# Optimization experiments

Measured on AMD Instinct MI355X. Metric: run time of the kernel, lower is better.

## Reference

```python
"""Hybrid decoder trunk: 2 interleaved layers (Jamba / Qwen3-Next style), mixer = layer % 2.

Layer 0: sliding-window (128) grouped-query attention with learned per-head sinks,
         ALiBi distance penalty and per-head QK RMS-norm, in banded 128-query blocks.
Layer 1: HGRN2 gated linear recurrence with state expansion (per-head 128x128 state),
         forget gate with learned layer-dependent lower bound, chunkwise form, output gate.
Every layer: mixer sub-layer then squared-ReLU MLP, each pre-RMSNorm + adaLN shift/scale/gate
from a per-sequence conditioning vector c.

Inputs : x (BATCH, SEQ, D_MODEL) f32, c (BATCH, D_MODEL) f32, plus parameters.
Output : (BATCH, SEQ, D_MODEL)
"""
import math
import jax, jax.numpy as jnp
from jax import lax

D_MODEL = 2048
BATCH = 1
SEQ = 8192
DEPTH = 2

N_MIXERS = 2
N_ATTN = (DEPTH + 1) // 2
N_HGRN = DEPTH // 2

ATTN_HEAD_DIM = 64
ATTN_HEADS = D_MODEL // ATTN_HEAD_DIM
ATTN_KV_HEADS = ATTN_HEADS // 8
ATTN_GROUP = ATTN_HEADS // ATTN_KV_HEADS
WINDOW = 128
BLOCK = 128
ATTN_Q_DIM = ATTN_HEADS * ATTN_HEAD_DIM
ATTN_KV_DIM = ATTN_KV_HEADS * ATTN_HEAD_DIM
ATTN_IN_DIM = ATTN_Q_DIM + 2 * ATTN_KV_DIM
ATTN_SCALE = 1.0 / math.sqrt(ATTN_HEAD_DIM)

HGRN_EXPAND = 128
HGRN_HEADS = D_MODEL // HGRN_EXPAND
HGRN_DK = HGRN_EXPAND
HGRN_DV = D_MODEL // HGRN_HEADS
HGRN_FDIM = HGRN_HEADS * HGRN_DK
HGRN_IDIM = HGRN_HEADS * HGRN_DV
HGRN_IN_DIM = 2 * HGRN_FDIM + 2 * HGRN_IDIM
HGRN_SCALE = 1.0 / math.sqrt(HGRN_DK)
CHUNK = 64

D_FF = 4 * D_MODEL
N_MOD = 6
EPS = 1e-6


def rms_norm(x, gain):
    xf = x.astype(jnp.float32)
    y = xf * lax.rsqrt(jnp.mean(xf * xf, axis=-1, keepdims=True) + EPS)
    return (y * gain.astype(jnp.float32)).astype(x.dtype)


def modulate(h, shift, scale):
    return h * (1.0 + scale[:, None, :]) + shift[:, None, :]


def alibi_slopes(n_heads):
    return jnp.exp2(-8.0 * jnp.arange(1, n_heads + 1, dtype=jnp.float32) / n_heads)


def swa_sink_attention(h, w_in, w_out, q_gain, k_gain, sinks):
    B, T, _ = h.shape
    nb = T // BLOCK
    proj = h @ w_in
    q, k, v = jnp.split(proj, [ATTN_Q_DIM, ATTN_Q_DIM + ATTN_KV_DIM], axis=-1)
    q = rms_norm(q.reshape(B, T, ATTN_HEADS, ATTN_HEAD_DIM), q_gain)
    k = rms_norm(k.reshape(B, T, ATTN_KV_HEADS, ATTN_HEAD_DIM), k_gain)
    v = v.reshape(B, T, ATTN_KV_HEADS, ATTN_HEAD_DIM)
    q = q.reshape(B, nb, BLOCK, ATTN_KV_HEADS, ATTN_GROUP, ATTN_HEAD_DIM)

    def band(a):
        ap = jnp.pad(a, ((0, 0), (BLOCK, 0), (0, 0), (0, 0)))
        ap = ap.reshape(B, nb + 1, BLOCK, ATTN_KV_HEADS, ATTN_HEAD_DIM)
        return jnp.concatenate([ap[:, :-1], ap[:, 1:]], axis=2)

    kb, vb = band(k), band(v)
    logits = jnp.einsum('bnqkgd,bnskd->bnkgqs', q, kb,
                        preferred_element_type=jnp.float32) * ATTN_SCALE

    kpos = jnp.arange(2 * BLOCK)
    dist = (jnp.arange(BLOCK) + BLOCK)[:, None] - kpos[None, :]
    in_band = (dist >= 0) & (dist < WINDOW)
    s_abs = (jnp.arange(nb) * BLOCK - BLOCK)[:, None, None] + kpos[None, None, :]
    valid = in_band[None] & (s_abs >= 0)
    slopes = alibi_slopes(ATTN_HEADS).reshape(ATTN_KV_HEADS, ATTN_GROUP)
    alibi = -slopes[:, :, None, None] * jnp.abs(dist).astype(jnp.float32)
    logits = jnp.where(valid[None, :, None, None], logits + alibi, -jnp.inf)

    sink = jnp.broadcast_to(
        sinks.astype(jnp.float32).reshape(1, 1, ATTN_KV_HEADS, ATTN_GROUP, 1, 1),
        logits.shape[:-1] + (1,))
    probs = jax.nn.softmax(jnp.concatenate([logits, sink], axis=-1), axis=-1)[..., :-1]
    out = jnp.einsum('bnkgqs,bnskd->bnqkgd', probs.astype(vb.dtype), vb)
    return out.reshape(B, T, ATTN_Q_DIM) @ w_out


def hgrn2_mixer(h, w_in, w_out, o_gain, lower_bound):
    B, T, _ = h.shape
    nc = T // CHUNK
    proj = (h @ w_in).astype(jnp.float32)
    q, f, v, g = jnp.split(proj, [HGRN_FDIM, 2 * HGRN_FDIM, 2 * HGRN_FDIM + HGRN_IDIM], axis=-1)
    q = jax.nn.silu(q) * HGRN_SCALE
    forget = lower_bound + (1.0 - lower_bound) * jax.nn.sigmoid(f)
    k = 1.0 - forget
    logf = jnp.log(forget)

    def to_chunks(a, d):
        return a.reshape(B, nc, CHUNK, HGRN_HEADS, d)

    q, k, logf = to_chunks(q, HGRN_DK), to_chunks(k, HGRN_DK), to_chunks(logf, HGRN_DK)
    v = to_chunks(v, HGRN_DV)
    b = jnp.cumsum(logf, axis=2)
    piv = b[:, :, CHUNK // 2 - 1:CHUNK // 2]

    causal = jnp.tril(jnp.ones((CHUNK, CHUNK), dtype=bool))
    a = jnp.einsum('bnchd,bnshd->bnhcs', q * jnp.exp(b - piv), k * jnp.exp(piv - b))
    a = jnp.where(causal, a, 0.0)
    o_intra = jnp.einsum('bnhcs,bnshv->bnchv', a, v)

    b_last = b[:, :, -1]
    upd = jnp.einsum('bnshd,bnshv->nbhdv', k * jnp.exp(b_last[:, :, None] - b), v)
    decay = jnp.exp(b_last).transpose(1, 0, 2, 3)

    def step(state, inp):
        dec, u = inp
        return dec[..., None] * state + u, state

    s0 = jnp.zeros((B, HGRN_HEADS, HGRN_DK, HGRN_DV), jnp.float32)
    _, s_before = lax.scan(step, s0, (decay, upd))
    o_inter = jnp.einsum('bnchd,nbhdv->bnchv', q * jnp.exp(b), s_before)

    o = (o_intra + o_inter).reshape(B, T, HGRN_HEADS, HGRN_DV)
    o = rms_norm(o, o_gain) * jax.nn.silu(g).reshape(B, T, HGRN_HEADS, HGRN_DV)
    return o.reshape(B, T, HGRN_IDIM).astype(h.dtype) @ w_out


def squared_relu_mlp(h, w1, w2):
    a = jax.nn.relu(h @ w1)
    return (a * a) @ w2


def setup_inputs(seed: int = 0) -> dict:
    key = jax.random.key(seed)
    ks = jax.random.split(key, 17)
    nrm = jax.random.normal
    f32 = jnp.float32
    x = nrm(ks[0], (BATCH, SEQ, D_MODEL), f32)
    c = nrm(ks[1], (BATCH, D_MODEL), f32)
    mod_w = nrm(ks[2], (DEPTH, D_MODEL, N_MOD * D_MODEL), f32) * (0.5 * D_MODEL ** -0.5)
    mod_b = nrm(ks[3], (DEPTH, N_MOD * D_MODEL), f32) * 0.02
    norm_mix = 1.0 + 0.05 * nrm(ks[4], (DEPTH, D_MODEL), f32)
    norm_mlp = 1.0 + 0.05 * nrm(ks[5], (DEPTH, D_MODEL), f32)
    attn_w_in = nrm(ks[6], (N_ATTN, D_MODEL, ATTN_IN_DIM), f32) * D_MODEL ** -0.5
    attn_w_out = nrm(ks[7], (N_ATTN, ATTN_Q_DIM, D_MODEL), f32) * ATTN_Q_DIM ** -0.5
    attn_q_gain = 1.0 + 0.05 * nrm(ks[8], (N_ATTN, ATTN_HEAD_DIM), f32)
    attn_k_gain = 1.0 + 0.05 * nrm(ks[9], (N_ATTN, ATTN_HEAD_DIM), f32)
    attn_sinks = nrm(ks[10], (N_ATTN, ATTN_HEADS), f32)
    hgrn_w_in = nrm(ks[11], (N_HGRN, D_MODEL, HGRN_IN_DIM), f32) * D_MODEL ** -0.5
    hgrn_w_out = nrm(ks[12], (N_HGRN, HGRN_IDIM, D_MODEL), f32) * HGRN_IDIM ** -0.5
    hgrn_o_gain = 1.0 + 0.05 * nrm(ks[13], (N_HGRN, HGRN_HEADS, HGRN_DV), f32)
    hgrn_lb_logits = 0.5 * nrm(ks[14], (DEPTH, HGRN_FDIM), f32)
    mlp_w1 = nrm(ks[15], (DEPTH, D_MODEL, D_FF), f32) * D_MODEL ** -0.5
    mlp_w2 = nrm(ks[16], (DEPTH, D_FF, D_MODEL), f32) * D_FF ** -0.5
    return {"x": x, "c": c, "mod_w": mod_w, "mod_b": mod_b,
            "norm_mix": norm_mix, "norm_mlp": norm_mlp,
            "attn_w_in": attn_w_in, "attn_w_out": attn_w_out,
            "attn_q_gain": attn_q_gain, "attn_k_gain": attn_k_gain, "attn_sinks": attn_sinks,
            "hgrn_w_in": hgrn_w_in, "hgrn_w_out": hgrn_w_out, "hgrn_o_gain": hgrn_o_gain,
            "hgrn_lb_logits": hgrn_lb_logits, "mlp_w1": mlp_w1, "mlp_w2": mlp_w2}


def reference(x, c, mod_w, mod_b, norm_mix, norm_mlp, attn_w_in, attn_w_out,
              attn_q_gain, attn_k_gain, attn_sinks, hgrn_w_in, hgrn_w_out, hgrn_o_gain,
              hgrn_lb_logits, mlp_w1, mlp_w2):
    lb_p = jax.nn.softmax(hgrn_lb_logits.astype(jnp.float32), axis=0)
    lower_bounds = jnp.cumsum(lb_p, axis=0) - lb_p[0]
    cond = jax.nn.silu(c)
    for i in range(DEPTH):
        mod = cond @ mod_w[i] + mod_b[i]
        sh1, sc1, g1, sh2, sc2, g2 = jnp.split(mod, N_MOD, axis=-1)
        h = modulate(rms_norm(x, norm_mix[i]), sh1, sc1)
        j = i // N_MIXERS
        if i % N_MIXERS == 0:
            y = swa_sink_attention(h, attn_w_in[j], attn_w_out[j], attn_q_gain[j],
                                   attn_k_gain[j], attn_sinks[j])
        else:
            y = hgrn2_mixer(h, hgrn_w_in[j], hgrn_w_out[j], hgrn_o_gain[j], lower_bounds[i])
        x = x + g1[:, None, :] * y
        h = modulate(rms_norm(x, norm_mlp[i]), sh2, sc2)
        x = x + g2[:, None, :] * squared_relu_mlp(h, mlp_w1[i], mlp_w2[i])
    return x
```

## Files before the change

### kernel.hip

```cpp
#include <hip/hip_runtime.h>
#include <hip/hip_cooperative_groups.h>
#include <cstdio>
#include <cstdint>
#include <cmath>
namespace pg8 {
#define PG8_LAS __attribute__((address_space(3)))
typedef unsigned short bf16_t;
typedef short bf16x8 __attribute__((ext_vector_type(8)));
typedef float f32x4 __attribute__((ext_vector_type(4)));
typedef unsigned u32x4 __attribute__((ext_vector_type(4)));
constexpr int BM = 256, BK = 64, HALF = 128, HTB = HALF * BK * 2  , STAGE_BYTES = 8 * HTB, NXCD = 8, WGM = 8;

__host__ __device__ __forceinline__ int lds_byte(int r, int c) { const int st = (r >> 4) * 2 + (c >> 5), rr = r & 15, cc = c & 31, ob = rr * 64 + cc * 2; return st * 1024 + (ob ^ (((ob >> 9) & 1) << 5)); }
__host__ __device__ __forceinline__ void stage_rc(int b, int& R, int& C) { const int st = b / 1024, sb = b % 1024, swz = sb ^ (((sb >> 9) & 1) << 5); R = (st >> 1) * 16 + swz / 64; C = (st & 1) * 32 + (swz % 64) / 2; }
__host__ __device__ __forceinline__ int perm32(int rho) { const int n = rho >> 4, i = rho & 15; return 8 * (i >> 2) + 4 * n + (i & 3); }

struct Unit { int pm, pn; };
struct Gemm { const bf16_t* A; const bf16_t* Bt; int M, N, K; };

struct StaticOrder {
    int nM, nN, nwg, G, c;
    __host__ __device__ void init(int M, int N, int G_, int c_) { nM = M / BM; nN = N / BM; nwg = nM * nN; G = G_; c = c_; }
    __host__ __device__ bool next(int i, Unit& u) const {
        const long L = (long)i * G + c; if (L >= nwg) return false;
// ... 500 lines not shown
        float qgv[16];
#pragma unroll
        for (int e = 0; e < 8; ++e) { qgv[e] = qg[8 * fq + e] * (0.125f * LOG2E); qgv[8 + e] = qg[32 + 8 * fq + e] * (0.125f * LOG2E); }
        float ar[4]; bool m0[4];
#pragma unroll
        for (int r = 0; r < 4; ++r) { ar[r] = slope * (float)(128 + fr - 4 * fq - r); m0[r] = fr < 4 * fq + r; }
        const float s16 = slope * 16.0f;
        for (int mt = 0; mt < 8; ++mt) {
            const int qi = 16 * mt + fr, t_abs = nb * 128 + qi;
            const u32x4 q0 = q0n, q1 = q1n;
            if (mt < 7) { const u32x4* qp = (const u32x4*)(QKV + (size_t)(t_abs + 16) * LDQ + h * 64 + 8 * fq); q0n = qp[0]; q1n = qp[4]; }
            float qf[16]; float ss = 0.f;
#pragma unroll
            for (int e = 0; e < 4; ++e) { qf[2 * e] = bflo(q0[e]); qf[2 * e + 1] = bfhi(q0[e]); qf[8 + 2 * e] = bflo(q1[e]); qf[8 + 2 * e + 1] = bfhi(q1[e]); }
#pragma unroll
            for (int e = 0; e < 16; ++e) ss += qf[e] * qf[e];
            ss += __shfl_xor(ss, 16); ss += __shfl_xor(ss, 32);
            const float rstd = rsqrtf(ss * (1.0f / 64.0f) + EPS);
            u32x4 qa, qb;
#pragma unroll
            for (int e = 0; e < 4; ++e) { qa[e] = cvt_pk_bf16(qf[2 * e] * rstd * qgv[2 * e], qf[2 * e + 1] * rstd * qgv[2 * e + 1]);
                                          qb[e] = cvt_pk_bf16(qf[8 + 2 * e] * rstd * qgv[8 + 2 * e], qf[8 + 2 * e + 1] * rstd * qgv[8 + 2 * e + 1]); }
            const bf16x8 Q0 = as_bf16x8(qa), Q1 = as_bf16x8(qb);
            f32x4 S[10];
#pragma unroll
            for (int jj = 0; jj < 9; ++jj) {
                const LAS bf16_t* kp_ = Ks + (16 * (mt + jj) + fr) * KST + 8 * fq;
                const bf16x8 K0 = *(const LAS bf16x8*)kp_, K1 = *(const LAS bf16x8*)(kp_ + 32);
                f32x4 a = {0.f, 0.f, 0.f, 0.f};
                a = mfma16(K0, Q0, a); a = mfma16(K1, Q1, a); S[jj] = a;
            }
            float mx = sink;
#pragma unroll
            for (int jj = 0; jj < 9; ++jj)
#pragma unroll
                for (int r = 0; r < 4; ++r) {
                    float lg = S[jj][r] - (ar[r] - s16 * (float)jj);
                    if (jj == 0) lg = m0[r] ? lg : -INFINITY;
                    if (jj == 8) lg = m0[r] ? -INFINITY : lg;
                    if (nb == 0) lg = (16 * (mt + jj) + 4 * fq + r >= 128) ? lg : -INFINITY;
                    S[jj][r] = lg; mx = fmaxf(mx, lg);
                }
            mx = fmaxf(mx, __shfl_xor(mx, 16)); mx = fmaxf(mx, __shfl_xor(mx, 32));
            float sum = 0.f;
#pragma unroll
            for (int jj = 0; jj < 9; ++jj)
#pragma unroll
                for (int r = 0; r < 4; ++r) { const float pv = __builtin_amdgcn_exp2f(S[jj][r] - mx); S[jj][r] = pv; sum += pv; }
            S[9] = (f32x4){0.f, 0.f, 0.f, 0.f};
            sum += __shfl_xor(sum, 16); sum += __shfl_xor(sum, 32);
            sum += __builtin_amdgcn_exp2f(sink - mx);
            const float inv = 1.0f / sum;
            f32x4 O[4];
#pragma unroll
            for (int dt = 0; dt < 4; ++dt) O[dt] = (f32x4){0.f, 0.f, 0.f, 0.f};
#pragma unroll
            for (int pp = 0; pp < 5; ++pp) {
                u32x4 pw; pw.x = cvt_pk_bf16(S[2 * pp][0], S[2 * pp][1]); pw.y = cvt_pk_bf16(S[2 * pp][2], S[2 * pp][3]);
                pw.z = cvt_pk_bf16(S[2 * pp + 1][0], S[2 * pp + 1][1]); pw.w = cvt_pk_bf16(S[2 * pp + 1][2], S[2 * pp + 1][3]);
                const bf16x8 P = as_bf16x8(pw);
                const int ka = 16 * (mt + 2 * pp) + 4 * fq;
#pragma unroll
                for (int dt = 0; dt < 4; ++dt) {
                    const LAS bf16_t* vrow = Vt + (16 * dt + fr) * VST + ka;
                    const u32x2 va = *(const LAS u32x2*)vrow, vb = *(const LAS u32x2*)(vrow + 16);
                    u32x4 vw; vw.x = va.x; vw.y = va.y; vw.z = vb.x; vw.w = vb.y;
                    O[dt] = mfma16(as_bf16x8(vw), P, O[dt]);
                }
            }
            bf16_t* orow = ATT + (size_t)t_abs * D + h * 64 + 4 * fq;
#pragma unroll
            for (int dt = 0; dt < 4; ++dt) { u32x2 w; w.x = cvt_pk_bf16(O[dt][0] * inv, O[dt][1] * inv); w.y = cvt_pk_bf16(O[dt][2] * inv, O[dt][3] * inv);
                *(u32x2*)(orow + 16 * dt) = w; }
        }
        __syncthreads();
    }
}

__device__ __forceinline__ void hgrn_h1(LAS unsigned char* lds, const bf16_t* LOGF, const bf16_t* Vh, bf16_t* US, float* DEC) {
    LAS float* B = (LAS float*)lds;
    LAS float* TOT = (LAS float*)(lds + 32768);
    LAS bf16_t* KT = (LAS bf16_t*)(lds + 34816);
    LAS bf16_t* VT = (LAS bf16_t*)(lds + 34816 + 18432);
    const int tid = pg8::opaque_tid(), lane = tid & 63, wid = tid >> 6, fr = lane & 15, fq = lane >> 4;
    const int d = tid & 127, seg = tid >> 7;
    u32x4 pl[2]; bf16_t pv[16];
#define H1_LOAD(unit_) do { const int n_ = (unit_) >> 4, h_ = (unit_) & 15, t0_ = n_ * 64; \
        _Pragma("unroll") for (int i = 0; i < 2; ++i) { const int idx = tid + 512 * i, row = idx >> 4, c8 = idx & 15; pl[i] = *(const u32x4*)(LOGF + (size_t)(t0_ + row) * D + h_ * 128 + 8 * c8); } \
        _Pragma("unroll") for (int i = 0; i < 16; ++i) pv[i] = Vh[(size_t)(t0_ + 16 * seg + i) * D + h_ * 128 + d]; } while (0)
    if ((int)blockIdx.x < 2048) H1_LOAD((int)blockIdx.x);
    for (int unit = blockIdx.x; unit < 2048; unit += gridDim.x) {
        const int n = unit >> 4, h = unit & 15;
#pragma unroll
        for (int i = 0; i < 2; ++i) { const int idx = tid + 512 * i;
            ((LAS f32x4*)B)[2 * idx] = (f32x4){bflo(pl[i].x), bfhi(pl[i].x), bflo(pl[i].y), bfhi(pl[i].y)};
            ((LAS f32x4*)B)[2 * idx + 1] = (f32x4){bflo(pl[i].z), bfhi(pl[i].z), bflo(pl[i].w), bfhi(pl[i].w)}; }
        bf16_t vv[16];
#pragma unroll
        for (int i = 0; i < 16; ++i) vv[i] = pv[i];
        __syncthreads();
        if (unit + (int)gridDim.x < 2048) H1_LOAD(unit + (int)gridDim.x);
        float lf[16], b[16]; float run = 0.f;
#pragma unroll
        for (int i = 0; i < 16; ++i) { lf[i] = B[(16 * seg + i) * 128 + d]; run += lf[i]; b[i] = run; }
        TOT[seg * 128 + d] = run;
        __syncthreads();
        float off = 0.f, tot = 0.f;
#pragma unroll
        for (int s2 = 0; s2 < 4; ++s2) { const float tv = TOT[s2 * 128 + d]; off += (s2 < seg) ? tv : 0.f; tot += tv; }
        u32x4 kw[2], vw[2];
#pragma unroll
        for (int i = 0; i < 16; i += 2) {
            const float k0 = (1.0f - __expf(lf[i])) * __expf(tot - (b[i] + off)), k1 = (1.0f - __expf(lf[i + 1])) * __expf(tot - (b[i + 1] + off));
            kw[i >> 3][(i >> 1) & 3] = cvt_pk_bf16(k0, k1);
            vw[i >> 3][(i >> 1) & 3] = (unsigned)vv[i] | ((unsigned)vv[i + 1] << 16);
        }
        *(LAS u32x4*)(KT + d * 72 + 16 * seg) = kw[0]; *(LAS u32x4*)(KT + d * 72 + 16 * seg + 8) = kw[1];
        *(LAS u32x4*)(VT + d * 72 + 16 * seg) = vw[0]; *(LAS u32x4*)(VT + d * 72 + 16 * seg + 8) = vw[1];
        if (seg == 0) DEC[(size_t)(n * 16 + h) * 128 + d] = __expf(tot);
        __syncthreads();
        const bf16x8 V0 = *(const LAS bf16x8*)(VT + (16 * wid + fr) * 72 + 8 * fq), V1 = *(const LAS bf16x8*)(VT + (16 * wid + fr) * 72 + 8 * fq + 32);
        bf16_t* urow = US + ((size_t)(n * 16 + h) * 128 + 16 * wid + fr) * 128 + 4 * fq;
#pragma unroll
        for (int dt = 0; dt < 8; ++dt) {
            const bf16x8 K0 = *(const LAS bf16x8*)(KT + (16 * dt + fr) * 72 + 8 * fq), K1 = *(const LAS bf16x8*)(KT + (16 * dt + fr) * 72 + 8 * fq + 32);
            f32x4 a = {0.f, 0.f, 0.f, 0.f};
            a = mfma16(K0, V0, a); a = mfma16(K1, V1, a);
            u32x2 w; w.x = cvt_pk_bf16(a[0], a[1]); w.y = cvt_pk_bf16(a[2], a[3]);
            *(u32x2*)(urow + 16 * dt) = w;
        }
        __syncthreads();
    }
}
__device__ __forceinline__ void hgrn_h2(const bf16_t* US, bf16_t* SS, const float* DEC) {
    for (int pidx = blockIdx.x * 512 + threadIdx.x; pidx < 131072; pidx += gridDim.x * 512) {
        const int e = 2 * pidx, h = e >> 14, dd = e & 127;
        float s0 = 0.f, s1 = 0.f;
        for (int n0 = 0; n0 < 128; n0 += 16) {
            unsigned u[16]; f32x2 dc[16];
#pragma unroll
            for (int i = 0; i < 16; ++i) { u[i] = __builtin_nontemporal_load((const unsigned*)(US + (size_t)(n0 + i) * 262144 + e)); dc[i] = *(const f32x2*)(DEC + (size_t)((n0 + i) * 16 + h) * 128 + dd); }
#pragma unroll
            for (int i = 0; i < 16; ++i) { *(unsigned*)(SS + (size_t)(n0 + i) * 262144 + e) = cvt_pk_bf16(s0, s1);
                s0 = dc[i].x * s0 + bflo(u[i]); s1 = dc[i].y * s1 + bfhi(u[i]); }
        }
    }
}
__device__ __forceinline__ void hgrn_h3(LAS unsigned char* lds, const bf16_t* LOGF, const bf16_t* Qh, const bf16_t* Vh, const bf16_t* Gh, const bf16_t* US, const float* og, bf16_t* OUT) {
    LAS float* B = (LAS float*)lds;
    LAS float* TOT = (LAS float*)(lds + 33792);
    LAS float* EP = (LAS float*)(lds + 35840);
    LAS bf16_t* QT = (LAS bf16_t*)(lds + 36352);
    LAS bf16_t* KQ = (LAS bf16_t*)(lds + 53760);
    LAS bf16_t* AM = (LAS bf16_t*)(lds + 71168);
    LAS bf16_t* VT = (LAS bf16_t*)(lds + 80384);
    LAS bf16_t* ST = (LAS bf16_t*)(lds + 98816);
    const int tid = pg8::opaque_tid(), lane = tid & 63, wid = tid >> 6, fr = lane & 15, fq = lane >> 4;
    const int d = tid & 127, seg = tid >> 7;
    u32x4 pl[2]; bf16_t pv[16], pq[16];
#define H3_LOAD(unit_) do { const int n_ = (unit_) >> 4, h_ = (unit_) & 15, t0_ = n_ * 64; \
        _Pragma("unroll") for (int i = 0; i < 2; ++i) { const int idx = tid + 512 * i, row = idx >> 4, c8 = idx & 15; pl[i] = *(const u32x4*)(LOGF + (size_t)(t0_ + row) * D + h_ * 128 + 8 * c8); } \
        _Pragma("unroll") for (int i = 0; i < 16; ++i) { pv[i] = Vh[(size_t)(t0_ + 16 * seg + i) * D + h_ * 128 + d]; pq[i] = Qh[(size_t)(t0_ + 16 * seg + i) * D + h_ * 128 + d]; } } while (0)
    if ((int)blockIdx.x < 2048) H3_LOAD((int)blockIdx.x);
    for (int unit = blockIdx.x; unit < 2048; unit += gridDim.x) {
        const int n = unit >> 4, h = unit & 15, t0 = n * 64;
#pragma unroll
        for (int i = 0; i < 2; ++i) { const int idx = tid + 512 * i;
            ((LAS f32x4*)B)[2 * idx] = (f32x4){bflo(pl[i].x), bfhi(pl[i].x), bflo(pl[i].y), bfhi(pl[i].y)};
            ((LAS f32x4*)B)[2 * idx + 1] = (f32x4){bflo(pl[i].z), bfhi(pl[i].z), bflo(pl[i].w), bfhi(pl[i].w)}; }
        bf16_t vv[16], qq[16];
#pragma unroll
        for (int i = 0; i < 16; ++i) { vv[i] = pv[i]; qq[i] = pq[i]; }
        __syncthreads();
        if (unit + (int)gridDim.x < 2048) H3_LOAD(unit + (int)gridDim.x);
        float lf[16], b[16]; float run = 0.f;
#pragma unroll
        for (int i = 0; i < 16; ++i) { lf[i] = B[(16 * seg + i) * 128 + d]; run += lf[i]; b[i] = run; }
        TOT[seg * 128 + d] = run;
        __syncthreads();
        const float t0v = TOT[d], t1v = TOT[128 + d], t2v = TOT[256 + d];
        const float off = (seg > 0 ? t0v : 0.f) + (seg > 1 ? t1v : 0.f) + (seg > 2 ? t2v : 0.f), piv = t0v + t1v;
        u32x4 vw[2];
#pragma unroll
        for (int i = 0; i < 16; ++i) {
            const float bi = b[i] + off; const int c = 16 * seg + i;
            const float qt = bf2f(qq[i]) * __expf(bi - piv), kt = (1.0f - __expf(lf[i])) * __expf(piv - bi);
            QT[c * 136 + d] = (bf16_t)(cvt_pk_bf16(qt, 0.f) & 0xffffu); KQ[c * 136 + d] = (bf16_t)(cvt_pk_bf16(kt, 0.f) & 0xffffu);
        }
#pragma unroll
        for (int i = 0; i < 16; i += 2) vw[i >> 3][(i >> 1) & 3] = (unsigned)vv[i] | ((unsigned)vv[i + 1] << 16);
        *(LAS u32x4*)(VT + d * 72 + 16 * seg) = vw[0]; *(LAS u32x4*)(VT + d * 72 + 16 * seg + 8) = vw[1];
        if (seg == 0) EP[d] = __expf(piv);
        __syncthreads();
        {
            const int v = tid >> 2, dq = (tid & 3) * 32;
            const u32x4* sp = (const u32x4*)(US + ((size_t)(n * 16 + h) * 128 + v) * 128 + dq);
#pragma unroll
            for (int i = 0; i < 4; ++i) { const u32x4 s = sp[i]; u32x4 w;
#pragma unroll
                for (int e = 0; e < 4; ++e) { const int dd = dq + 8 * i + 2 * e; w[e] = cvt_pk_bf16(bflo(s[e]) * EP[dd], bfhi(s[e]) * EP[dd + 1]); }
                *(LAS u32x4*)(ST + v * 136 + dq + 8 * i) = w; }
        }
        {
            const int ct = wid >> 1;
#pragma unroll
            for (int sti = 0; sti < 2; ++sti) {
                const int st = 2 * (wid & 1) + sti;
                f32x4 a = {0.f, 0.f, 0.f, 0.f};
                if (st <= ct) {
#pragma unroll
                    for (int ks = 0; ks < 4; ++ks) {
                        const bf16x8 Kf = *(const LAS bf16x8*)(KQ + (16 * st + fr) * 136 + 8 * fq + 32 * ks), Qf = *(const LAS bf16x8*)(QT + (16 * ct + fr) * 136 + 8 * fq + 32 * ks);
                        a = mfma16(Kf, Qf, a);
                    }
                }
                const int c = 16 * ct + fr, s = 16 * st + 4 * fq;
#pragma unroll
                for (int r = 0; r < 4; ++r) a[r] = (st <= ct && s + r <= c) ? a[r] : 0.f;
                u32x2 w; w.x = cvt_pk_bf16(a[0], a[1]); w.y = cvt_pk_bf16(a[2], a[3]);
                *(LAS u32x2*)(AM + c * 72 + s) = w;
            }
        }
        __syncthreads();
        {
            bf16x8 Sf[4], Vf[2];
#pragma unroll
            for (int ks = 0; ks < 4; ++ks) Sf[ks] = *(const LAS bf16x8*)(ST + (16 * wid + fr) * 136 + 8 * fq + 32 * ks);
#pragma unroll
            for (int ks = 0; ks < 2; ++ks) Vf[ks] = *(const LAS bf16x8*)(VT + (16 * wid + fr) * 72 + 8 * fq + 32 * ks);
#pragma unroll
            for (int ct = 0; ct < 4; ++ct) {
                f32x4 a = {0.f, 0.f, 0.f, 0.f};
#pragma unroll
                for (int ks = 0; ks < 4; ++ks) a = mfma16(Sf[ks], *(const LAS bf16x8*)(QT + (16 * ct + fr) * 136 + 8 * fq + 32 * ks), a);
#pragma unroll
                for (int ks = 0; ks < 2; ++ks) a = mfma16(Vf[ks], *(const LAS bf16x8*)(AM + (16 * ct + fr) * 72 + 8 * fq + 32 * ks), a);
                *(LAS f32x4*)(B + (16 * ct + fr) * 132 + 16 * wid + 4 * fq) = a;
            }
        }
        __syncthreads();
        {
            const int c = tid >> 3, v0 = (tid & 7) * 16;
            f32x4 o[4]; float ss = 0.f;
#pragma unroll
            for (int i = 0; i < 4; ++i) { o[i] = *(const LAS f32x4*)(B + c * 132 + v0 + 4 * i); ss += (o[i].x * o[i].x + o[i].y * o[i].y) + (o[i].z * o[i].z + o[i].w * o[i].w); }
            ss += __shfl_xor(ss, 1); ss += __shfl_xor(ss, 2); ss += __shfl_xor(ss, 4);
            const float rstd = rsqrtf(ss * (1.0f / 128.0f) + EPS);
            const u32x4* gp = (const u32x4*)(Gh + (size_t)(t0 + c) * D + h * 128 + v0);
            const u32x4 g0 = gp[0], g1 = gp[1];
            const f32x4* ogp = (const f32x4*)(og + h * 128 + v0);
            u32x4 w0, w1;
#pragma unroll
            for (int i = 0; i < 2; ++i) { const f32x4 ga = ogp[i];
                w0[2 * i] = cvt_pk_bf16(o[i].x * rstd * ga.x * bflo(g0[2 * i]), o[i].y * rstd * ga.y * bfhi(g0[2 * i]));
                w0[2 * i + 1] = cvt_pk_bf16(o[i].z * rstd * ga.z * bflo(g0[2 * i + 1]), o[i].w * rstd * ga.w * bfhi(g0[2 * i + 1])); }
#pragma unroll
            for (int i = 0; i < 2; ++i) { const f32x4 ga = ogp[2 + i];
                w1[2 * i] = cvt_pk_bf16(o[2 + i].x * rstd * ga.x * bflo(g1[2 * i]), o[2 + i].y * rstd * ga.y * bfhi(g1[2 * i]));
                w1[2 * i + 1] = cvt_pk_bf16(o[2 + i].z * rstd * ga.z * bflo(g1[2 * i + 1]), o[2 + i].w * rstd * ga.w * bfhi(g1[2 * i + 1])); }
            u32x4* op = (u32x4*)(OUT + (size_t)(t0 + c) * D + h * 128 + v0);
            op[0] = w0; op[1] = w1;
        }
        __syncthreads();
    }
}

#define XB_TMO      128
#define XB_XCNT(j)  (256  + 64 * (j))
#define XB_XSUB(j)  (1280 + 64 * (j))
#define XB_XGEN(j)  (2304 + 64 * (j))
#define XB_TOP      3328
#define XB_TOPGEN   3392
#define XCD_BAR_WORDS 3456
#define XB_SPIN_CAP (1u << 18)

__device__ __forceinline__ unsigned xb_ld(unsigned* p)              { return __hip_atomic_load(p, __ATOMIC_RELAXED, __HIP_MEMORY_SCOPE_AGENT); }
__device__ __forceinline__ unsigned xb_add(unsigned* p, unsigned v) { return __hip_atomic_fetch_add(p, v, __ATOMIC_RELAXED, __HIP_MEMORY_SCOPE_AGENT); }
__device__ __forceinline__ unsigned xb_xcc_id() { return (unsigned)__builtin_amdgcn_s_getreg((3 << 11) | 20) & 0xFu; }
#define XB_SPIN(cond, bar) do { unsigned _sp = 0; while (cond) { __builtin_amdgcn_s_sleep(1); \
    if ((++_sp & 255u) == 0u) { if (xb_ld(&(bar)[XB_TMO])) break; if (_sp > XB_SPIN_CAP) { atomicAdd(&(bar)[XB_TMO], 1u); break; } } } } while (0)

struct XcdBarrier {
    unsigned* bar; unsigned x;
    volatile LAS unsigned* st;
};

__device__ __forceinline__ XcdBarrier xcd_barrier_post(unsigned* bar, volatile LAS unsigned* st) {
    XcdBarrier b; b.bar = bar; b.x = xb_xcc_id(); b.st = st;
    if (threadIdx.x == 0) (void)xb_add(&bar[XB_XCNT(b.x)], 1u);
    return b;
}
__device__ __forceinline__ void xcd_barrier_complete(unsigned* bar, unsigned x, unsigned& nloc, unsigned& nx) {
    const unsigned G = gridDim.x * gridDim.y * gridDim.z;
    unsigned sum, cnt, mine, sp = 0u;
    for (;;) {
        sum = 0u; cnt = 0u; mine = 0u;
#pragma unroll
        for (unsigned j = 0; j < 16; ++j) { const unsigned c = xb_ld(&bar[XB_XCNT(j)]); sum += c; cnt += (c > 0u) ? 1u : 0u; mine = (j == x) ? c : mine; }
        if (sum == G) break;
        __builtin_amdgcn_s_sleep(1);
        if ((++sp & 255u) == 0u) { if (xb_ld(&bar[XB_TMO])) break; if (sp > XB_SPIN_CAP) { atomicAdd(&bar[XB_TMO], 1u); break; } }
    }
    nloc = mine > 0u ? mine : 1u; nx = cnt > 0u ? cnt : 1u;
}

__device__ __forceinline__ void xcd_barrier(const XcdBarrier& b) {
    asm volatile("s_waitcnt vmcnt(0)" ::: "memory");
    __syncthreads();
    if (threadIdx.x == 0) {
        unsigned* bar = b.bar;
        __builtin_amdgcn_s_waitcnt(0);
        unsigned nloc = b.st[0], nx = b.st[1];
        if (nloc == 0u) { xcd_barrier_complete(bar, b.x, nloc, nx); b.st[0] = nloc; b.st[1] = nx; }
        const unsigned old = xb_add(&bar[XB_XSUB(b.x)], 1u);
        const unsigned gen = old / nloc;
        if (old + 1u == (gen + 1u) * nloc) {
            __builtin_amdgcn_fence(__ATOMIC_RELEASE, "agent");
            asm volatile("s_waitcnt vmcnt(0)" ::: "memory");
            const unsigned og = xb_add(&bar[XB_TOP], 1u);
            const unsigned tg = og / nx;
            if (og + 1u == (tg + 1u) * nx) xb_add(&bar[XB_TOPGEN], 1u);
            else XB_SPIN(xb_ld(&bar[XB_TOPGEN]) == tg, bar);
            __builtin_amdgcn_fence(__ATOMIC_ACQUIRE, "agent");
            xb_add(&bar[XB_XGEN(b.x)], 1u);
            asm volatile("s_waitcnt vmcnt(0)" ::: "memory");
        } else {
            XB_SPIN(xb_ld(&bar[XB_XGEN(b.x)]) == gen, bar);
            __builtin_amdgcn_fence(__ATOMIC_ACQUIRE, "agent");
            asm volatile("s_waitcnt vmcnt(0)" ::: "memory");
        }
    }
    __syncthreads();
}

__global__ void __launch_bounds__(512, 2) fwd_megakernel(Params p) {
    extern __shared__ __attribute__((aligned(16))) unsigned char lds_raw[];
    LAS unsigned char* lds = (LAS unsigned char*)lds_raw;
    cg::grid_group grid = cg::this_grid();
    unsigned char* ws = p.ws;
    const float* MOD = (const float*)(ws + WS_MOD);
    bf16_t* H = (bf16_t*)(ws + WS_H); bf16_t* QKV = (bf16_t*)(ws + WS_QKV); bf16_t* ATT = (bf16_t*)(ws + WS_ATT); bf16_t* XA = (bf16_t*)(ws + WS_XA);   bf16_t* ACT = (bf16_t*)(ws + WS_ACT);
    bf16_t* QH = (bf16_t*)(ws + WS_QH); bf16_t* LOGF = (bf16_t*)(ws + WS_LOGF); bf16_t* VH = (bf16_t*)(ws + WS_VH); bf16_t* GH = (bf16_t*)(ws + WS_GH); bf16_t* US = (bf16_t*)(ws + WS_US); bf16_t* SS = (bf16_t*)(ws + WS_SS); float* DEC = (float*)(ws + WS_DEC);
    const int G = gridDim.x, bx = blockIdx.x;

    if (threadIdx.x < 16) ((LAS unsigned*)(lds + MISC_OFF))[threadIdx.x] = 0u;
    __syncthreads();
// ... 80 lines not shown
```

Baseline: 1.711 ms.

## Merge HGRN chunk pairs to halve inter-chunk state scan length

The HGRN2 chunkwise recurrence now treats pairs of 64-token chunks as one 128-token super-chunk for the inter-chunk state pass. H1 combines two sub-chunk state updates (the first scaled by the second's decay) into one state update per super-chunk, so US/DEC and the sequential scan in H2 shrink to half the length. H3 recomputes the first sub-chunk's intra-super-chunk state contribution locally with an extra MFMA pass so it can produce the state for the second sub-chunk. This trades extra on-chip compute and LDS in H3 for less global state traffic and a shorter serial scan.

New measurement: 1.689 ms. About the same (-1.3%).

```diff
diff --git a/kernel.hip b/kernel.hip
--- a/kernel.hip
+++ b/kernel.hip
@@ -606,61 +606,68 @@
     LAS float* TOT = (LAS float*)(lds + 32768);
     LAS bf16_t* KT = (LAS bf16_t*)(lds + 34816);
     LAS bf16_t* VT = (LAS bf16_t*)(lds + 34816 + 18432);
+    LAS float* EB = (LAS float*)(lds + 71680);
     const int tid = pg8::opaque_tid(), lane = tid & 63, wid = tid >> 6, fr = lane & 15, fq = lane >> 4;
     const int d = tid & 127, seg = tid >> 7;
     u32x4 pl[2]; bf16_t pv[16];
-#define H1_LOAD(unit_) do { const int n_ = (unit_) >> 4, h_ = (unit_) & 15, t0_ = n_ * 64; \
+#define H1_LOAD(su_) do { const int u_ = (su_) >> 1, t0_ = (u_ >> 4) * 128 + 64 * ((su_) & 1), h_ = u_ & 15; \
         _Pragma("unroll") for (int i = 0; i < 2; ++i) { const int idx = tid + 512 * i, row = idx >> 4, c8 = idx & 15; pl[i] = *(const u32x4*)(LOGF + (size_t)(t0_ + row) * D + h_ * 128 + 8 * c8); } \
         _Pragma("unroll") for (int i = 0; i < 16; ++i) pv[i] = Vh[(size_t)(t0_ + 16 * seg + i) * D + h_ * 128 + d]; } while (0)
-    if ((int)blockIdx.x < 2048) H1_LOAD((int)blockIdx.x);
-    for (int unit = blockIdx.x; unit < 2048; unit += gridDim.x) {
-        const int n = unit >> 4, h = unit & 15;
-#pragma unroll
-        for (int i = 0; i < 2; ++i) { const int idx = tid + 512 * i;
-            ((LAS f32x4*)B)[2 * idx] = (f32x4){bflo(pl[i].x), bfhi(pl[i].x), bflo(pl[i].y), bfhi(pl[i].y)};
-            ((LAS f32x4*)B)[2 * idx + 1] = (f32x4){bflo(pl[i].z), bfhi(pl[i].z), bflo(pl[i].w), bfhi(pl[i].w)}; }
-        bf16_t vv[16];
-#pragma unroll
-        for (int i = 0; i < 16; ++i) vv[i] = pv[i];
-        __syncthreads();
-        if (unit + (int)gridDim.x < 2048) H1_LOAD(unit + (int)gridDim.x);
-        float lf[16], b[16]; float run = 0.f;
-#pragma unroll
-        for (int i = 0; i < 16; ++i) { lf[i] = B[(16 * seg + i) * 128 + d]; run += lf[i]; b[i] = run; }
-        TOT[seg * 128 + d] = run;
-        __syncthreads();
-        float off = 0.f, tot = 0.f;
-#pragma unroll
-        for (int s2 = 0; s2 < 4; ++s2) { const float tv = TOT[s2 * 128 + d]; off += (s2 < seg) ? tv : 0.f; tot += tv; }
-        u32x4 kw[2], vw[2];
-#pragma unroll
-        for (int i = 0; i < 16; i += 2) {
-            const float k0 = (1.0f - __expf(lf[i])) * __expf(tot - (b[i] + off)), k1 = (1.0f - __expf(lf[i + 1])) * __expf(tot - (b[i + 1] + off));
-            kw[i >> 3][(i >> 1) & 3] = cvt_pk_bf16(k0, k1);
-            vw[i >> 3][(i >> 1) & 3] = (unsigned)vv[i] | ((unsigned)vv[i + 1] << 16);
+    if ((int)blockIdx.x < 1024) H1_LOAD(2 * (int)blockIdx.x);
+    for (int unit = blockIdx.x; unit < 1024; unit += gridDim.x) {
+        const int N = unit >> 4, h = unit & 15;
+        f32x4 accA[8]; float totA = 0.f;
+#pragma unroll
+        for (int sub = 0; sub < 2; ++sub) {
+#pragma unroll
+            for (int i = 0; i < 2; ++i) { const int idx = tid + 512 * i;
+                ((LAS f32x4*)B)[2 * idx] = (f32x4){bflo(pl[i].x), bfhi(pl[i].x), bflo(pl[i].y), bfhi(pl[i].y)};
+                ((LAS f32x4*)B)[2 * idx + 1] = (f32x4){bflo(pl[i].z), bfhi(pl[i].z), bflo(pl[i].w), bfhi(pl[i].w)}; }
+            bf16_t vv[16];
+#pragma unroll
+            for (int i = 0; i < 16; ++i) vv[i] = pv[i];
+            __syncthreads();
+            if (sub == 0) H1_LOAD(2 * unit + 1); else if (unit + (int)gridDim.x < 1024) H1_LOAD(2 * (unit + (int)gridDim.x));
+            float lf[16], b[16]; float run = 0.f;
+#pragma unroll
+            for (int i = 0; i < 16; ++i) { lf[i] = B[(16 * seg + i) * 128 + d]; run += lf[i]; b[i] = run; }
+            TOT[seg * 128 + d] = run;
+            __syncthreads();
+            float off = 0.f, tot = 0.f;
+#pragma unroll
+            for (int s2 = 0; s2 < 4; ++s2) { const float tv = TOT[s2 * 128 + d]; off += (s2 < seg) ? tv : 0.f; tot += tv; }
+            u32x4 kw[2], vw[2];
+#pragma unroll
+            for (int i = 0; i < 16; i += 2) {
+                const float k0 = (1.0f - __expf(lf[i])) * __expf(tot - (b[i] + off)), k1 = (1.0f - __expf(lf[i + 1])) * __expf(tot - (b[i + 1] + off));
+                kw[i >> 3][(i >> 1) & 3] = cvt_pk_bf16(k0, k1);
+                vw[i >> 3][(i >> 1) & 3] = (unsigned)vv[i] | ((unsigned)vv[i + 1] << 16);
+            }
+            *(LAS u32x4*)(KT + d * 72 + 16 * seg) = kw[0]; *(LAS u32x4*)(KT + d * 72 + 16 * seg + 8) = kw[1];
+            *(LAS u32x4*)(VT + d * 72 + 16 * seg) = vw[0]; *(LAS u32x4*)(VT + d * 72 + 16 * seg + 8) = vw[1];
+            if (seg == 0) { if (sub == 0) totA = tot; else { EB[d] = __expf(tot); DEC[(size_t)(N * 16 + h) * 128 + d] = __expf(totA + tot); } }
+            __syncthreads();
+            const bf16x8 V0 = *(const LAS bf16x8*)(VT + (16 * wid + fr) * 72 + 8 * fq), V1 = *(const LAS bf16x8*)(VT + (16 * wid + fr) * 72 + 8 * fq + 32);
+            bf16_t* urow = US + ((size_t)(N * 16 + h) * 128 + 16 * wid + fr) * 128 + 4 * fq;
+#pragma unroll
+            for (int dt = 0; dt < 8; ++dt) {
+                const bf16x8 K0 = *(const LAS bf16x8*)(KT + (16 * dt + fr) * 72 + 8 * fq), K1 = *(const LAS bf16x8*)(KT + (16 * dt + fr) * 72 + 8 * fq + 32);
+                f32x4 a = {0.f, 0.f, 0.f, 0.f};
+                a = mfma16(K0, V0, a); a = mfma16(K1, V1, a);
+                if (sub == 0) accA[dt] = a;
+                else { const f32x4 e4 = *(const LAS f32x4*)(EB + 16 * dt + 4 * fq); const f32x4 u = accA[dt] * e4 + a;
+                    u32x2 w; w.x = cvt_pk_bf16(u[0], u[1]); w.y = cvt_pk_bf16(u[2], u[3]);
+                    *(u32x2*)(urow + 16 * dt) = w; }
+            }
+            __syncthreads();
         }
-        *(LAS u32x4*)(KT + d * 72 + 16 * seg) = kw[0]; *(LAS u32x4*)(KT + d * 72 + 16 * seg + 8) = kw[1];
-        *(LAS u32x4*)(VT + d * 72 + 16 * seg) = vw[0]; *(LAS u32x4*)(VT + d * 72 + 16 * seg + 8) = vw[1];
-        if (seg == 0) DEC[(size_t)(n * 16 + h) * 128 + d] = __expf(tot);
-        __syncthreads();
-        const bf16x8 V0 = *(const LAS bf16x8*)(VT + (16 * wid + fr) * 72 + 8 * fq), V1 = *(const LAS bf16x8*)(VT + (16 * wid + fr) * 72 + 8 * fq + 32);
-        bf16_t* urow = US + ((size_t)(n * 16 + h) * 128 + 16 * wid + fr) * 128 + 4 * fq;
-#pragma unroll
-        for (int dt = 0; dt < 8; ++dt) {
-            const bf16x8 K0 = *(const LAS bf16x8*)(KT + (16 * dt + fr) * 72 + 8 * fq), K1 = *(const LAS bf16x8*)(KT + (16 * dt + fr) * 72 + 8 * fq + 32);
-            f32x4 a = {0.f, 0.f, 0.f, 0.f};
-            a = mfma16(K0, V0, a); a = mfma16(K1, V1, a);
-            u32x2 w; w.x = cvt_pk_bf16(a[0], a[1]); w.y = cvt_pk_bf16(a[2], a[3]);
-            *(u32x2*)(urow + 16 * dt) = w;
-        }
-        __syncthreads();
     }
 }
 __device__ __forceinline__ void hgrn_h2(const bf16_t* US, bf16_t* SS, const float* DEC) {
     for (int pidx = blockIdx.x * 512 + threadIdx.x; pidx < 131072; pidx += gridDim.x * 512) {
         const int e = 2 * pidx, h = e >> 14, dd = e & 127;
         float s0 = 0.f, s1 = 0.f;
-        for (int n0 = 0; n0 < 128; n0 += 16) {
+        for (int n0 = 0; n0 < 64; n0 += 16) {
             unsigned u[16]; f32x2 dc[16];
 #pragma unroll
             for (int i = 0; i < 16; ++i) { u[i] = __builtin_nontemporal_load((const unsigned*)(US + (size_t)(n0 + i) * 262144 + e)); dc[i] = *(const f32x2*)(DEC + (size_t)((n0 + i) * 16 + h) * 128 + dd); }
@@ -672,6 +679,7 @@
 }
 __device__ __forceinline__ void hgrn_h3(LAS unsigned char* lds, const bf16_t* LOGF, const bf16_t* Qh, const bf16_t* Vh, const bf16_t* Gh, const bf16_t* US, const float* og, bf16_t* OUT) {
     LAS float* B = (LAS float*)lds;
+    LAS bf16_t* KTA = (LAS bf16_t*)lds;
     LAS float* TOT = (LAS float*)(lds + 33792);
     LAS float* EP = (LAS float*)(lds + 35840);
     LAS bf16_t* QT = (LAS bf16_t*)(lds + 36352);
@@ -679,113 +687,142 @@
     LAS bf16_t* AM = (LAS bf16_t*)(lds + 71168);
     LAS bf16_t* VT = (LAS bf16_t*)(lds + 80384);
     LAS bf16_t* ST = (LAS bf16_t*)(lds + 98816);
+    LAS float* EA = (LAS float*)(lds + 133632);
     const int tid = pg8::opaque_tid(), lane = tid & 63, wid = tid >> 6, fr = lane & 15, fq = lane >> 4;
     const int d = tid & 127, seg = tid >> 7;
     u32x4 pl[2]; bf16_t pv[16], pq[16];
-#define H3_LOAD(unit_) do { const int n_ = (unit_) >> 4, h_ = (unit_) & 15, t0_ = n_ * 64; \
+#define H3_LOAD(su_) do { const int u_ = (su_) >> 1, t0_ = (u_ >> 4) * 128 + 64 * ((su_) & 1), h_ = u_ & 15; \
         _Pragma("unroll") for (int i = 0; i < 2; ++i) { const int idx = tid + 512 * i, row = idx >> 4, c8 = idx & 15; pl[i] = *(const u32x4*)(LOGF + (size_t)(t0_ + row) * D + h_ * 128 + 8 * c8); } \
         _Pragma("unroll") for (int i = 0; i < 16; ++i) { pv[i] = Vh[(size_t)(t0_ + 16 * seg + i) * D + h_ * 128 + d]; pq[i] = Qh[(size_t)(t0_ + 16 * seg + i) * D + h_ * 128 + d]; } } while (0)
-    if ((int)blockIdx.x < 2048) H3_LOAD((int)blockIdx.x);
-    for (int unit = blockIdx.x; unit < 2048; unit += gridDim.x) {
-        const int n = unit >> 4, h = unit & 15, t0 = n * 64;
-#pragma unroll
-        for (int i = 0; i < 2; ++i) { const int idx = tid + 512 * i;
-            ((LAS f32x4*)B)[2 * idx] = (f32x4){bflo(pl[i].x), bfhi(pl[i].x), bflo(pl[i].y), bfhi(pl[i].y)};
-            ((LAS f32x4*)B)[2 * idx + 1] = (f32x4){bflo(pl[i].z), bfhi(pl[i].z), bflo(pl[i].w), bfhi(pl[i].w)}; }
-        bf16_t vv[16], qq[16];
-#pragma unroll
-        for (int i = 0; i < 16; ++i) { vv[i] = pv[i]; qq[i] = pq[i]; }
-        __syncthreads();
-        if (unit + (int)gridDim.x < 2048) H3_LOAD(unit + (int)gridDim.x);
-        float lf[16], b[16]; float run = 0.f;
-#pragma unroll
-        for (int i = 0; i < 16; ++i) { lf[i] = B[(16 * seg + i) * 128 + d]; run += lf[i]; b[i] = run; }
-        TOT[seg * 128 + d] = run;
-        __syncthreads();
-        const float t0v = TOT[d], t1v = TOT[128 + d], t2v = TOT[256 + d];
-        const float off = (seg > 0 ? t0v : 0.f) + (seg > 1 ? t1v : 0.f) + (seg > 2 ? t2v : 0.f), piv = t0v + t1v;
-        u32x4 vw[2];
-#pragma unroll
-        for (int i = 0; i < 16; ++i) {
-            const float bi = b[i] + off; const int c = 16 * seg + i;
-            const float qt = bf2f(qq[i]) * __expf(bi - piv), kt = (1.0f - __expf(lf[i])) * __expf(piv - bi);
-            QT[c * 136 + d] = (bf16_t)(cvt_pk_bf16(qt, 0.f) & 0xffffu); KQ[c * 136 + d] = (bf16_t)(cvt_pk_bf16(kt, 0.f) & 0xffffu);
+    if ((int)blockIdx.x < 1024) H3_LOAD(2 * (int)blockIdx.x);
+    for (int unit = blockIdx.x; unit < 1024; unit += gridDim.x) {
+        const int N = unit >> 4, h = unit & 15;
+        f32x4 accU[8];
+#pragma unroll
+        for (int sub = 0; sub < 2; ++sub) {
+            const int t0 = N * 128 + 64 * sub;
+#pragma unroll
+            for (int i = 0; i < 2; ++i) { const int idx = tid + 512 * i;
+                ((LAS f32x4*)B)[2 * idx] = (f32x4){bflo(pl[i].x), bfhi(pl[i].x), bflo(pl[i].y), bfhi(pl[i].y)};
+                ((LAS f32x4*)B)[2 * idx + 1] = (f32x4){bflo(pl[i].z), bfhi(pl[i].z), bflo(pl[i].w), bfhi(pl[i].w)}; }
+            bf16_t vv[16], qq[16];
+#pragma unroll
+            for (int i = 0; i < 16; ++i) { vv[i] = pv[i]; qq[i] = pq[i]; }
+            u32x2 sraw[8];
+            if (sub == 1) { const bf16_t* sp2 = US + ((size_t)(N * 16 + h) * 128 + 16 * wid + fr) * 128 + 4 * fq;
+#pragma unroll
+                for (int dt = 0; dt < 8; ++dt) sraw[dt] = *(const u32x2*)(sp2 + 16 * dt); }
+            __syncthreads();
+            if (sub == 0) H3_LOAD(2 * unit + 1); else if (unit + (int)gridDim.x < 1024) H3_LOAD(2 * (unit + (int)gridDim.x));
+            float lf[16], b[16]; float run = 0.f;
+#pragma unroll
+            for (int i = 0; i < 16; ++i) { lf[i] = B[(16 * seg + i) * 128 + d]; run += lf[i]; b[i] = run; }
+            TOT[seg * 128 + d] = run;
+            __syncthreads();
+            const float t0v = TOT[d], t1v = TOT[128 + d], t2v = TOT[256 + d], t3v = TOT[384 + d];
+            const float off = (seg > 0 ? t0v : 0.f) + (seg > 1 ? t1v : 0.f) + (seg > 2 ? t2v : 0.f), piv = t0v + t1v, tot = (t0v + t1v) + (t2v + t3v);
+            u32x4 vw[2], kw[2];
+#pragma unroll
+            for (int i = 0; i < 16; ++i) {
+                const float bi = b[i] + off; const int c = 16 * seg + i;
+                const float kk = 1.0f - __expf(lf[i]);
+                const float qt = bf2f(qq[i]) * __expf(bi - piv), kt = kk * __expf(piv - bi);
+                QT[c * 136 + d] = (bf16_t)(cvt_pk_bf16(qt, 0.f) & 0xffffu); KQ[c * 136 + d] = (bf16_t)(cvt_pk_bf16(kt, 0.f) & 0xffffu);
+                if (sub == 0) { const float kh = kk * __expf(tot - bi); lf[i] = kh; }
+            }
+#pragma unroll
+            for (int i = 0; i < 16; i += 2) { vw[i >> 3][(i >> 1) & 3] = (unsigned)vv[i] | ((unsigned)vv[i + 1] << 16); if (sub == 0) kw[i >> 3][(i >> 1) & 3] = cvt_pk_bf16(lf[i], lf[i + 1]); }
+            *(LAS u32x4*)(VT + d * 72 + 16 * seg) = vw[0]; *(LAS u32x4*)(VT + d * 72 + 16 * seg + 8) = vw[1];
+            if (sub == 0) { *(LAS u32x4*)(KTA + d * 72 + 16 * seg) = kw[0]; *(LAS u32x4*)(KTA + d * 72 + 16 * seg + 8) = kw[1]; }
+            if (seg == 0) { EP[d] = __expf(piv); if (sub == 0) EA[d] = __expf(tot); }
+            __syncthreads();
+            if (sub == 0) {
+                const int v = tid >> 2, dq = (tid & 3) * 32;
+                const u32x4* sp = (const u32x4*)(US + ((size_t)(N * 16 + h) * 128 + v) * 128 + dq);
+#pragma unroll
+                for (int i = 0; i < 4; ++i) { const u32x4 s = sp[i]; u32x4 w;
+#pragma unroll
+                    for (int e = 0; e < 4; ++e) { const int dd = dq + 8 * i + 2 * e; w[e] = cvt_pk_bf16(bflo(s[e]) * EP[dd], bfhi(s[e]) * EP[dd + 1]); }
+                    *(LAS u32x4*)(ST + v * 136 + dq + 8 * i) = w; }
+            } else {
+#pragma unroll
+                for (int dt = 0; dt < 8; ++dt) { const f32x4 ea = *(const LAS f32x4*)(EA + 16 * dt + 4 * fq), ep = *(const LAS f32x4*)(EP + 16 * dt + 4 * fq);
+                    const f32x4 sv = {bflo(sraw[dt].x), bfhi(sraw[dt].x), bflo(sraw[dt].y), bfhi(sraw[dt].y)};
+                    const f32x4 r = (sv * ea + accU[dt]) * ep;
+                    u32x2 w; w.x = cvt_pk_bf16(r[0], r[1]); w.y = cvt_pk_bf16(r[2], r[3]);
+                    *(LAS u32x2*)(ST + (16 * wid + fr) * 136 + 16 * dt + 4 * fq) = w; }
+            }
+            {
+                const int ct = wid >> 1;
+#pragma unroll
+                for (int sti = 0; sti < 2; ++sti) {
+                    const int st = 2 * (wid & 1) + sti;
+                    f32x4 a = {0.f, 0.f, 0.f, 0.f};
+                    if (st <= ct) {
+#pragma unroll
+                        for (int ks = 0; ks < 4; ++ks) {
+                            const bf16x8 Kf = *(const LAS bf16x8*)(KQ + (16 * st + fr) * 136 + 8 * fq + 32 * ks), Qf = *(const LAS bf16x8*)(QT + (16 * ct + fr) * 136 + 8 * fq + 32 * ks);
+                            a = mfma16(Kf, Qf, a);
+                        }
+                    }
+                    const int c = 16 * ct + fr, s = 16 * st + 4 * fq;
+#pragma unroll
+                    for (int r = 0; r < 4; ++r) a[r] = (st <= ct && s + r <= c) ? a[r] : 0.f;
+                    u32x2 w; w.x = cvt_pk_bf16(a[0], a[1]); w.y = cvt_pk_bf16(a[2], a[3]);
+                    *(LAS u32x2*)(AM + c * 72 + s) = w;
+                }
+            }
+            if (sub == 0) {
+                const bf16x8 V0 = *(const LAS bf16x8*)(VT + (16 * wid + fr) * 72 + 8 * fq), V1 = *(const LAS bf16x8*)(VT + (16 * wid + fr) * 72 + 8 * fq + 32);
+#pragma unroll
+                for (int dt = 0; dt < 8; ++dt) {
+                    const bf16x8 K0 = *(const LAS bf16x8*)(KTA + (16 * dt + fr) * 72 + 8 * fq), K1 = *(const LAS bf16x8*)(KTA + (16 * dt + fr) * 72 + 8 * fq + 32);
+                    f32x4 a = {0.f, 0.f, 0.f, 0.f};
+                    a = mfma16(K0, V0, a); a = mfma16(K1, V1, a); accU[dt] = a;
+                }
+            }
+            __syncthreads();
+            {
+                bf16x8 Sf[4], Vf[2];
+#pragma unroll
+                for (int ks = 0; ks < 4; ++ks) Sf[ks] = *(const LAS bf16x8*)(ST + (16 * wid + fr) * 136 + 8 * fq + 32 * ks);
+#pragma unroll
+                for (int ks = 0; ks < 2; ++ks) Vf[ks] = *(const LAS bf16x8*)(VT + (16 * wid + fr) * 72 + 8 * fq + 32 * ks);
+#pragma unroll
+                for (int ct = 0; ct < 4; ++ct) {
+                    f32x4 a = {0.f, 0.f, 0.f, 0.f};
+#pragma unroll
+                    for (int ks = 0; ks < 4; ++ks) a = mfma16(Sf[ks], *(const LAS bf16x8*)(QT + (16 * ct + fr) * 136 + 8 * fq + 32 * ks), a);
+#pragma unroll
+                    for (int ks = 0; ks < 2; ++ks) a = mfma16(Vf[ks], *(const LAS bf16x8*)(AM + (16 * ct + fr) * 72 + 8 * fq + 32 * ks), a);
+                    *(LAS f32x4*)(B + (16 * ct + fr) * 132 + 16 * wid + 4 * fq) = a;
+                }
+            }
+            __syncthreads();
+            {
+                const int c = tid >> 3, v0 = (tid & 7) * 16;
+                f32x4 o[4]; float ss = 0.f;
+#pragma unroll
+                for (int i = 0; i < 4; ++i) { o[i] = *(const LAS f32x4*)(B + c * 132 + v0 + 4 * i); ss += (o[i].x * o[i].x + o[i].y * o[i].y) + (o[i].z * o[i].z + o[i].w * o[i].w); }
+                ss += __shfl_xor(ss, 1); ss += __shfl_xor(ss, 2); ss += __shfl_xor(ss, 4);
+                const float rstd = rsqrtf(ss * (1.0f / 128.0f) + EPS);
+                const u32x4* gp = (const u32x4*)(Gh + (size_t)(t0 + c) * D + h * 128 + v0);
+                const u32x4 g0 = gp[0], g1 = gp[1];
+                const f32x4* ogp = (const f32x4*)(og + h * 128 + v0);
+                u32x4 w0, w1;
+#pragma unroll
+                for (int i = 0; i < 2; ++i) { const f32x4 ga = ogp[i];
+                    w0[2 * i] = cvt_pk_bf16(o[i].x * rstd * ga.x * bflo(g0[2 * i]), o[i].y * rstd * ga.y * bfhi(g0[2 * i]));
+                    w0[2 * i + 1] = cvt_pk_bf16(o[i].z * rstd * ga.z * bflo(g0[2 * i + 1]), o[i].w * rstd * ga.w * bfhi(g0[2 * i + 1])); }
+#pragma unroll
+                for (int i = 0; i < 2; ++i) { const f32x4 ga = ogp[2 + i];
+                    w1[2 * i] = cvt_pk_bf16(o[2 + i].x * rstd * ga.x * bflo(g1[2 * i]), o[2 + i].y * rstd * ga.y * bfhi(g1[2 * i]));
+                    w1[2 * i + 1] = cvt_pk_bf16(o[2 + i].z * rstd * ga.z * bflo(g1[2 * i + 1]), o[2 + i].w * rstd * ga.w * bfhi(g1[2 * i + 1])); }
+                u32x4* op = (u32x4*)(OUT + (size_t)(t0 + c) * D + h * 128 + v0);
+                op[0] = w0; op[1] = w1;
+            }
+            __syncthreads();
         }
-#pragma unroll
-        for (int i = 0; i < 16; i += 2) vw[i >> 3][(i >> 1) & 3] = (unsigned)vv[i] | ((unsigned)vv[i + 1] << 16);
-        *(LAS u32x4*)(VT + d * 72 + 16 * seg) = vw[0]; *(LAS u32x4*)(VT + d * 72 + 16 * seg + 8) = vw[1];
-        if (seg == 0) EP[d] = __expf(piv);
-        __syncthreads();
-        {
-            const int v = tid >> 2, dq = (tid & 3) * 32;
-            const u32x4* sp = (const u32x4*)(US + ((size_t)(n * 16 + h) * 128 + v) * 128 + dq);
-#pragma unroll
-            for (int i = 0; i < 4; ++i) { const u32x4 s = sp[i]; u32x4 w;
-#pragma unroll
-                for (int e = 0; e < 4; ++e) { const int dd = dq + 8 * i + 2 * e; w[e] = cvt_pk_bf16(bflo(s[e]) * EP[dd], bfhi(s[e]) * EP[dd + 1]); }
-                *(LAS u32x4*)(ST + v * 136 + dq + 8 * i) = w; }
-        }
-        {
-            const int ct = wid >> 1;
-#pragma unroll
-            for (int sti = 0; sti < 2; ++sti) {
-                const int st = 2 * (wid & 1) + sti;
-                f32x4 a = {0.f, 0.f, 0.f, 0.f};
-                if (st <= ct) {
-#pragma unroll
-                    for (int ks = 0; ks < 4; ++ks) {
-                        const bf16x8 Kf = *(const LAS bf16x8*)(KQ + (16 * st + fr) * 136 + 8 * fq + 32 * ks), Qf = *(const LAS bf16x8*)(QT + (16 * ct + fr) * 136 + 8 * fq + 32 * ks);
-                        a = mfma16(Kf, Qf, a);
-                    }
-                }
-                const int c = 16 * ct + fr, s = 16 * st + 4 * fq;
-#pragma unroll
-                for (int r = 0; r < 4; ++r) a[r] = (st <= ct && s + r <= c) ? a[r] : 0.f;
-                u32x2 w; w.x = cvt_pk_bf16(a[0], a[1]); w.y = cvt_pk_bf16(a[2], a[3]);
-                *(LAS u32x2*)(AM + c * 72 + s) = w;
-            }
-        }
-        __syncthreads();
-        {
-            bf16x8 Sf[4], Vf[2];
-#pragma unroll
-            for (int ks = 0; ks < 4; ++ks) Sf[ks] = *(const LAS bf16x8*)(ST + (16 * wid + fr) * 136 + 8 * fq + 32 * ks);
-#pragma unroll
-            for (int ks = 0; ks < 2; ++ks) Vf[ks] = *(const LAS bf16x8*)(VT + (16 * wid + fr) * 72 + 8 * fq + 32 * ks);
-#pragma unroll
-            for (int ct = 0; ct < 4; ++ct) {
-                f32x4 a = {0.f, 0.f, 0.f, 0.f};
-#pragma unroll
-                for (int ks = 0; ks < 4; ++ks) a = mfma16(Sf[ks], *(const LAS bf16x8*)(QT + (16 * ct + fr) * 136 + 8 * fq + 32 * ks), a);
-#pragma unroll
-                for (int ks = 0; ks < 2; ++ks) a = mfma16(Vf[ks], *(const LAS bf16x8*)(AM + (16 * ct + fr) * 72 + 8 * fq + 32 * ks), a);
-                *(LAS f32x4*)(B + (16 * ct + fr) * 132 + 16 * wid + 4 * fq) = a;
-            }
-        }
-        __syncthreads();
-        {
-            const int c = tid >> 3, v0 = (tid & 7) * 16;
-            f32x4 o[4]; float ss = 0.f;
-#pragma unroll
-            for (int i = 0; i < 4; ++i) { o[i] = *(const LAS f32x4*)(B + c * 132 + v0 + 4 * i); ss += (o[i].x * o[i].x + o[i].y * o[i].y) + (o[i].z * o[i].z + o[i].w * o[i].w); }
-            ss += __shfl_xor(ss, 1); ss += __shfl_xor(ss, 2); ss += __shfl_xor(ss, 4);
-            const float rstd = rsqrtf(ss * (1.0f / 128.0f) + EPS);
-            const u32x4* gp = (const u32x4*)(Gh + (size_t)(t0 + c) * D + h * 128 + v0);
-            const u32x4 g0 = gp[0], g1 = gp[1];
-            const f32x4* ogp = (const f32x4*)(og + h * 128 + v0);
-            u32x4 w0, w1;
-#pragma unroll
-            for (int i = 0; i < 2; ++i) { const f32x4 ga = ogp[i];
-                w0[2 * i] = cvt_pk_bf16(o[i].x * rstd * ga.x * bflo(g0[2 * i]), o[i].y * rstd * ga.y * bfhi(g0[2 * i]));
-                w0[2 * i + 1] = cvt_pk_bf16(o[i].z * rstd * ga.z * bflo(g0[2 * i + 1]), o[i].w * rstd * ga.w * bfhi(g0[2 * i + 1])); }
-#pragma unroll
-            for (int i = 0; i < 2; ++i) { const f32x4 ga = ogp[2 + i];
-                w1[2 * i] = cvt_pk_bf16(o[2 + i].x * rstd * ga.x * bflo(g1[2 * i]), o[2 + i].y * rstd * ga.y * bfhi(g1[2 * i]));
-                w1[2 * i + 1] = cvt_pk_bf16(o[2 + i].z * rstd * ga.z * bflo(g1[2 * i + 1]), o[2 + i].w * rstd * ga.w * bfhi(g1[2 * i + 1])); }
-            u32x4* op = (u32x4*)(OUT + (size_t)(t0 + c) * D + h * 128 + v0);
-            op[0] = w0; op[1] = w1;
-        }
-        __syncthreads();
     }
 }
 
```
